# Kernel optimization log

Measured on AMD Instinct MI355X. Metric: run time of the kernel, lower is better.

Reference implementation:

```python
"""One inference step (DEPTH layers) of a hybrid decoder with Hymba-style parallel head groups.

Each layer: RMSNorm -> one combined input projection whose columns are split into
  [q (16 heads x 64) | k (4 kv heads x 64) | v (4 x 64) | conv GLU value (1024) | conv GLU gate (1024)];
  head group A: sliding-window (128) grouped-query attention with learned per-head sinks and
  partial rotary (first 16 of 64 dims, theta 500000), evaluated in banded 128-query blocks;
  head group B: Conformer convolution module (GLU -> causal depthwise conv width 31 -> LayerNorm over
  channels -> swish), whose closing pointwise projection is its rows of the shared output projection;
  concat(group A, group B) -> one output projection -> residual add;
  RMSNorm -> squared-ReLU MLP (4*D_MODEL) -> residual add.  Final RMSNorm.

Inputs:
  x_prompt   (BATCH, SEQ, D_MODEL)        positions 0..SEQ-1
  x_sample   (DEC_BATCH, DEC_SEQ, D_MODEL) positions PAST_LEN..PAST_LEN+DEC_SEQ-1
  cache_k    (DEPTH, DEC_BATCH, min(WINDOW, PAST_LEN), N_KV_HEADS, HEAD_DIM)  rotated keys of the last window positions
  cache_v    (DEPTH, DEC_BATCH, min(WINDOW, PAST_LEN), N_KV_HEADS, HEAD_DIM)
  cache_conv (DEPTH, DEC_BATCH, CONV_W-1, CONV_CH)   last GLU outputs (depthwise conv inputs)
  followed by the weights (leading DEPTH axis).
Output tuple:
  (y_prompt (BATCH, SEQ, D_MODEL),
   y_sample (DEC_BATCH, DEC_SEQ, D_MODEL),
   prompt_k (DEPTH, BATCH, WINDOW, N_KV_HEADS, HEAD_DIM), prompt_v (same),
   prompt_conv (DEPTH, BATCH, CONV_W-1, CONV_CH),
   sample_k (DEPTH, DEC_BATCH, min(WINDOW, PAST_LEN), N_KV_HEADS, HEAD_DIM), sample_v (same),
   sample_conv (DEPTH, DEC_BATCH, CONV_W-1, CONV_CH))
The sample buffers are the updated window / convolution buffers (old rows shifted out, new rows appended).
"""
import jax
import jax.numpy as jnp
from jax import lax

D_MODEL = 2048
BATCH = 16
SEQ = 2048
DEPTH = 1
DEC_BATCH = 128
DEC_SEQ = 1
PAST_LEN = 16384

HEAD_DIM = 64
N_HEADS = 16
N_KV_HEADS = 4
GROUP = N_HEADS // N_KV_HEADS
WINDOW = 128
BLOCK = WINDOW
ROT_DIM = HEAD_DIM // 4
ROPE_THETA = 500000.0
ATTN_SCALE = HEAD_DIM ** -0.5
Q_DIM = N_HEADS * HEAD_DIM
KV_DIM = N_KV_HEADS * HEAD_DIM
CONV_CH = D_MODEL - Q_DIM
CONV_W = 31
MIX_WIDTH = Q_DIM + CONV_CH
IN_DIM = Q_DIM + 2 * KV_DIM + 2 * CONV_CH
D_FF = 4 * D_MODEL
EPS = 1e-5


def _rms_norm(x, g):
    xf = x.astype(jnp.float32)
    y = xf * lax.rsqrt(jnp.mean(xf * xf, axis=-1, keepdims=True) + EPS)
    return (y * g.astype(jnp.float32)).astype(x.dtype)


def _partial_rope(x, pos):
    half = ROT_DIM // 2
    inv_freq = jnp.power(jnp.float32(ROPE_THETA), -jnp.arange(half, dtype=jnp.float32) * 2.0 / ROT_DIM)
    ang = pos.astype(jnp.float32)[:, None] * inv_freq[None, :]
    cos = jnp.cos(ang)[None, :, None, :]
    sin = jnp.sin(ang)[None, :, None, :]
    xr = x[..., :ROT_DIM].astype(jnp.float32)
    x1, x2 = xr[..., :half], xr[..., half:]
    rot = jnp.concatenate([x1 * cos - x2 * sin, x2 * cos + x1 * sin], axis=-1).astype(x.dtype)
    return jnp.concatenate([rot, x[..., ROT_DIM:]], axis=-1)


def _project_in(hn, w_in, b_in, pos):
    n, t, _ = hn.shape
    z = hn @ w_in + b_in
    o1, o2, o3, o4 = Q_DIM, Q_DIM + KV_DIM, Q_DIM + 2 * KV_DIM, Q_DIM + 2 * KV_DIM + CONV_CH
    q = z[..., :o1].reshape(n, t, N_HEADS, HEAD_DIM)
    k = z[..., o1:o2].reshape(n, t, N_KV_HEADS, HEAD_DIM)
    v = z[..., o2:o3].reshape(n, t, N_KV_HEADS, HEAD_DIM)
    u = z[..., o3:o4] * jax.nn.sigmoid(z[..., o4:])
    return _partial_rope(q, pos), _partial_rope(k, pos), v, u


def _sink_softmax(s, mask, sink):
    s = jnp.where(mask, s, -jnp.inf)
    m = jnp.maximum(jnp.max(s, axis=-1, keepdims=True), sink)
    p = jnp.exp(s - m)
    return p / (jnp.sum(p, axis=-1, keepdims=True) + jnp.exp(sink - m))


def _banded_window_attention(q, k, v, sinks):
    n, t = q.shape[:2]
    nb = t // BLOCK
    qb = q.reshape(n, nb, BLOCK, N_KV_HEADS, GROUP, HEAD_DIM)
    kb = k.reshape(n, nb, BLOCK, N_KV_HEADS, HEAD_DIM)
    vb = v.reshape(n, nb, BLOCK, N_KV_HEADS, HEAD_DIM)

    def with_prev(xb):
        prev = jnp.concatenate([jnp.zeros_like(xb[:, :1]), xb[:, :-1]], axis=1)
        return jnp.concatenate([prev, xb], axis=2)

    kk, vv = with_prev(kb), with_prev(vb)
    s = jnp.einsum('bnqhgd,bnshd->bnhgqs', qb, kk, preferred_element_type=jnp.float32) * ATTN_SCALE
    i = jnp.arange(BLOCK)[:, None]
    j = jnp.arange(2 * BLOCK)[None, :]
    rel = i + BLOCK - j
    band = (rel >= 0) & (rel < WINDOW)
    has_prev = (jnp.arange(nb) > 0)[:, None, None] | (j >= BLOCK)[None]
    mask = (band[None] & has_prev)[None, :, None, None]
    sink = sinks.astype(jnp.float32).reshape(1, 1, N_KV_HEADS, GROUP, 1, 1)
    p = _sink_softmax(s, mask, sink)
    o = jnp.einsum('bnhgqs,bnshd->bnqhgd', p.astype(v.dtype), vv)
    return o.reshape(n, t, Q_DIM)


def _window_cache_attention(q, k, v, buf_k, buf_v, sinks):
    n, t = q.shape[:2]
    wb = buf_k.shape[1]
    kk = jnp.concatenate([buf_k.astype(k.dtype), k], axis=1)
    vv = jnp.concatenate([buf_v.astype(v.dtype), v], axis=1)
    qg = q.reshape(n, t, N_KV_HEADS, GROUP, HEAD_DIM)
    s = jnp.einsum('bqhgd,bshd->bhgqs', qg, kk, preferred_element_type=jnp.float32) * ATTN_SCALE
    q_pos = PAST_LEN + jnp.arange(t)
    k_pos = PAST_LEN - wb + jnp.arange(wb + t)
    rel = q_pos[:, None] - k_pos[None, :]
    mask = ((rel >= 0) & (rel < WINDOW))[None, None, None]
    sink = sinks.astype(jnp.float32).reshape(1, N_KV_HEADS, GROUP, 1, 1)
    p = _sink_softmax(s, mask, sink)
    o = jnp.einsum('bhgqs,bshd->bqhgd', p.astype(vv.dtype), vv)
    return o.reshape(n, t, Q_DIM), kk[:, -wb:], vv[:, -wb:]


def _conv_branch(u_ext, conv_w, conv_b, ln_g, ln_b):
    y = lax.conv_general_dilated(
        u_ext, conv_w[:, None, :].astype(u_ext.dtype), window_strides=(1,), padding='VALID',
        dimension_numbers=('NWC', 'WIO', 'NWC'), feature_group_count=u_ext.shape[-1])
    y = (y + conv_b).astype(jnp.float32)
    mu = jnp.mean(y, axis=-1, keepdims=True)
    yc = y - mu
    var = jnp.mean(yc * yc, axis=-1, keepdims=True)
    yn = yc * lax.rsqrt(var + EPS) * ln_g.astype(jnp.float32) + ln_b.astype(jnp.float32)
    return (yn * jax.nn.sigmoid(yn)).astype(u_ext.dtype)


def _merge_and_mlp(h, attn_o, conv_o, w_out, b_out, norm2_g, w_up, w_down):
    h = h + jnp.concatenate([attn_o, conv_o], axis=-1) @ w_out + b_out
    hn = _rms_norm(h, norm2_g)
    return h + jnp.square(jax.nn.relu(hn @ w_up)) @ w_down


def setup_inputs(seed: int = 0) -> dict:
    key = jax.random.key(seed)
    ks = jax.random.split(key, 20)
    f32 = jnp.float32
    wb = min(WINDOW, PAST_LEN)
    nrm = lambda k, shape, scale: jax.random.normal(k, shape, f32) * scale
    return {
        'x_prompt': nrm(ks[0], (BATCH, SEQ, D_MODEL), 1.0),
        'x_sample': nrm(ks[1], (DEC_BATCH, DEC_SEQ, D_MODEL), 1.0),
        'cache_k': nrm(ks[2], (DEPTH, DEC_BATCH, wb, N_KV_HEADS, HEAD_DIM), 1.0),
        'cache_v': nrm(ks[3], (DEPTH, DEC_BATCH, wb, N_KV_HEADS, HEAD_DIM), 1.0),
        'cache_conv': nrm(ks[4], (DEPTH, DEC_BATCH, CONV_W - 1, CONV_CH), 0.5),
        'norm1_g': 1.0 + nrm(ks[5], (DEPTH, D_MODEL), 0.02),
        'w_in': nrm(ks[6], (DEPTH, D_MODEL, IN_DIM), D_MODEL ** -0.5),
        'b_in': nrm(ks[7], (DEPTH, IN_DIM), 0.02),
        'attn_sinks': nrm(ks[8], (DEPTH, N_HEADS), 0.5),
        'conv_w': nrm(ks[9], (DEPTH, CONV_W, CONV_CH), CONV_W ** -0.5),
        'conv_b': nrm(ks[10], (DEPTH, CONV_CH), 0.02),
        'conv_ln_g': 1.0 + nrm(ks[11], (DEPTH, CONV_CH), 0.02),
        'conv_ln_b': nrm(ks[12], (DEPTH, CONV_CH), 0.02),
        'w_out': nrm(ks[13], (DEPTH, MIX_WIDTH, D_MODEL), MIX_WIDTH ** -0.5),
        'b_out': nrm(ks[14], (DEPTH, D_MODEL), 0.02),
        'norm2_g': 1.0 + nrm(ks[15], (DEPTH, D_MODEL), 0.02),
        'w_up': nrm(ks[16], (DEPTH, D_MODEL, D_FF), D_MODEL ** -0.5),
        'w_down': nrm(ks[17], (DEPTH, D_FF, D_MODEL), D_FF ** -0.5),
        'final_norm_g': 1.0 + nrm(ks[18], (D_MODEL,), 0.02),
    }


def reference(x_prompt, x_sample, cache_k, cache_v, cache_conv, norm1_g, w_in, b_in, attn_sinks,
              conv_w, conv_b, conv_ln_g, conv_ln_b, w_out, b_out, norm2_g, w_up, w_down, final_norm_g):
    t_p = x_prompt.shape[1]
    t_s = x_sample.shape[1]
    pos_p = jnp.arange(t_p, dtype=jnp.int32)
    pos_s = PAST_LEN + jnp.arange(t_s, dtype=jnp.int32)
    wp = min(WINDOW, t_p)
    hp, hs = x_prompt, x_sample
    pk, pv, pc, sk, sv, sc = [], [], [], [], [], []
    for l in range(DEPTH):
        q, k, v, u = _project_in(_rms_norm(hp, norm1_g[l]), w_in[l], b_in[l], pos_p)
        a_o = _banded_window_attention(q, k, v, attn_sinks[l])
        c_o = _conv_branch(jnp.pad(u, ((0, 0), (CONV_W - 1, 0), (0, 0))),
                           conv_w[l], conv_b[l], conv_ln_g[l], conv_ln_b[l])
        hp = _merge_and_mlp(hp, a_o, c_o, w_out[l], b_out[l], norm2_g[l], w_up[l], w_down[l])
        pk.append(k[:, -wp:])
        pv.append(v[:, -wp:])
        pc.append(u[:, -(CONV_W - 1):])
        q, k, v, u = _project_in(_rms_norm(hs, norm1_g[l]), w_in[l], b_in[l], pos_s)
        a_o, nk, nv = _window_cache_attention(q, k, v, cache_k[l], cache_v[l], attn_sinks[l])
        u_ext = jnp.concatenate([cache_conv[l].astype(u.dtype), u], axis=1)
        c_o = _conv_branch(u_ext, conv_w[l], conv_b[l], conv_ln_g[l], conv_ln_b[l])
        hs = _merge_and_mlp(hs, a_o, c_o, w_out[l], b_out[l], norm2_g[l], w_up[l], w_down[l])
        sk.append(nk)
        sv.append(nv)
        sc.append(u_ext[:, -(CONV_W - 1):])
    y_prompt = _rms_norm(hp, final_norm_g)
    y_sample = _rms_norm(hs, final_norm_g)
    return (y_prompt, y_sample, jnp.stack(pk), jnp.stack(pv), jnp.stack(pc),
            jnp.stack(sk), jnp.stack(sv), jnp.stack(sc))
```

## Files before the change

kernel.hip:

```cpp
#include <hip/hip_runtime.h>
#include <hip/hip_cooperative_groups.h>
#include <cstdio>
#include <cstdint>
namespace cg = cooperative_groups;

#ifndef PROBE_REP
#define PROBE_REP -1
#endif
#ifndef MK_LAUNCHES
#define MK_LAUNCHES 1
#endif

constexpr int DM = 2048, NBATCH = 16, SEQ = 2048, MP = NBATCH * SEQ, MS = 128, MR = MP + MS, RPAD = 33024;
constexpr int QD = 1024, KVD = 256, CCH = 1024, IN_DIM = 3584, DFF = 8192, CONVW = 31;
constexpr float EPS = 1e-5f;
constexpr float C2 = 0.125f * 1.4426950408889634f;
constexpr float LOG2E = 1.4426950408889634f;
constexpr size_t O_Y = 0, O_PK = 67371008, O_PV = 67895296, O_PC = 68419584, O_SK = 68911104, O_SV = 73105408, O_SC = 77299712;
constexpr size_t MiB = 1u << 20;
constexpr size_t WS_WIN = 0, WS_WOUT = 14 * MiB, WS_WUP = 22 * MiB, WS_WDN = 54 * MiB;
constexpr size_t WS_ROPE = 86 * MiB, WS_BPERM = 86 * MiB + 256 * 1024, WS_ROWSS = 86 * MiB + 512 * 1024, WS_ROWSS2 = 86 * MiB + 768 * 1024;
constexpr size_t WS_PART = 87 * MiB;
constexpr size_t WS_A = 90 * MiB;
constexpr size_t WS_Q = 219 * MiB;
// ... 72 lines not shown
                    if (isS) dst = out + O_SC + ((size_t)((row - MP) * 30 + 29)) * CCH + c;
                    if (dst) { *(f32x4*)dst = o[0]; *(f32x4*)(dst + 4) = o[1]; }
                } else {
                    f32x4 c0, c1, s0, s1;
                    if (dorope) { const float* rp = rope + (size_t)(isP ? t : SEQ) * 16; c0 = *(const f32x4*)rp; c1 = *(const f32x4*)(rp + 4); s0 = *(const f32x4*)(rp + 8); s1 = *(const f32x4*)(rp + 12);
                        if (fq == 0) { s0 = -s0; s1 = -s1; } }
#pragma unroll
                    for (int bj = 0; bj < 2; ++bj) {
                        f32x4 v0 = acc[ai][bj][m][0] + bv[bj][0], v1 = acc[ai][bj][m][1] + bv[bj][1];
                        if (dorope) {
                            f32x4 p0, p1;
#pragma unroll
                            for (int e = 0; e < 4; ++e) { p0[e] = __shfl_xor(v0[e], 16); p1[e] = __shfl_xor(v1[e], 16); }
                            if (fq < 2) { v0 = v0 * c0 + p0 * s0; v1 = v1 * c1 + p1 * s1; }
                        }
                        const int col = bj * HALF + colw;
                        const u32x4 w = pk8(v0, v1);
                        if (pn < 4) {
                            const int qc = pn * 256 + col, hq = qc >> 6, d = qc & 63;
                            *(u32x4*)(Q + (size_t)(b * 16 + hq) * (SEQ * 64) + (size_t)(((((t >> 5) * 4 + (d >> 4)) * 2 + ((d >> 3) & 1)) * 32 + (t & 31)) * 8)) = w; }
                        else {
                            if (pn == 4) {
                                const int kvh = col >> 6, d = col & 63;
                                *(u32x4*)(Kb + (size_t)(b * 4 + kvh) * (SEQ * 64) + (size_t)(((((t >> 5) * 4 + (d >> 4)) * 2 + ((d >> 3) & 1)) * 32 + (t & 31)) * 8)) = w; }
                            else if (isP) {
                                const int kvh = col >> 6, d = col & 63, kb = t >> 5, kap = t & 31;
                                const int i = kap & 3, hh = (kap >> 2) & 1, j = kap >> 3, s = j >> 1, e0 = 4 * (j & 1) + i;
                                bf16_t* vp = Vp + (size_t)(b * 4 + kvh) * (SEQ * 64) + (size_t)((((kb * 2 + (d >> 5)) * 2 + s) * 2 + hh) * 256) + (d & 31) * 8 + e0;
                                vp[0] = (bf16_t)(w.x & 0xffffu); vp[8] = (bf16_t)(w.x >> 16); vp[16] = (bf16_t)(w.y & 0xffffu); vp[24] = (bf16_t)(w.y >> 16);
                                vp[32] = (bf16_t)(w.z & 0xffffu); vp[40] = (bf16_t)(w.z >> 16); vp[48] = (bf16_t)(w.w & 0xffffu); vp[56] = (bf16_t)(w.w >> 16);
                            }
                            float* dst = nullptr;
                            if (isP && t >= SEQ - 128) dst = out + (pn == 4 ? O_PK : O_PV) + ((size_t)(b * 128 + t - (SEQ - 128))) * KVD + col;
                            if (isS) dst = out + (pn == 4 ? O_SK : O_SV) + ((size_t)((row - MP) * 128 + 127)) * KVD + col;
                            if (dst) { *(f32x4*)dst = v0; *(f32x4*)(dst + 4) = v1; }
                        }
                    }
                }
            }
    }
};

struct EpiOut {
    static constexpr bool PERM = true, AFTER_DRAIN = false;
    const float *xp, *bias; bf16_t* HB; float* rowss;
    __device__ __forceinline__ void operator()(const f32x4 (&acc)[2][2][4][2], const Unit& u, int wr, int wc, int fr, int fq) const {
        const int colb = u.pn * BM + wc * 32 + 8 * fq;
        f32x4 bv[2][2];
#pragma unroll
        for (int bj = 0; bj < 2; ++bj)
#pragma unroll
            for (int n = 0; n < 2; ++n) bv[bj][n] = *(const f32x4*)(bias + colb + bj * HALF + 4 * n);
#pragma unroll
        for (int ai = 0; ai < 2; ++ai)
#pragma unroll
            for (int m = 0; m < 4; ++m) {
                const int row = u.pm * BM + ai * HALF + wr * 64 + m * 16 + fr;
                const float* xr = xp + (size_t)row * DM;
                float ss = 0.f;
#pragma unroll
                for (int bj = 0; bj < 2; ++bj) {
                    const int col = colb + bj * HALF;
                    const f32x4 v0 = acc[ai][bj][m][0] + bv[bj][0] + *(const f32x4*)(xr + col), v1 = acc[ai][bj][m][1] + bv[bj][1] + *(const f32x4*)(xr + col + 4);
                    *(u32x4*)(HB + (size_t)row * DM + col) = pk8(v0, v1);
                    ss += sumsq8(v0, v1);
                }
                ss += __shfl_xor(ss, 16); ss += __shfl_xor(ss, 32);
                if (fq == 0) unsafeAtomicAdd(rowss + row, ss);
            }
    }
};

struct EpiUp {
    static constexpr bool PERM = true, AFTER_DRAIN = false;
    bf16_t* ACT; const float* rowss;
    __device__ __forceinline__ void operator()(const f32x4 (&acc)[2][2][4][2], const Unit& u, int wr, int wc, int fr, int fq) const {
        const int colb = u.pn * BM + wc * 32 + 8 * fq;
#pragma unroll
        for (int ai = 0; ai < 2; ++ai)
#pragma unroll
            for (int m = 0; m < 4; ++m) {
                const int row = u.pm * BM + ai * HALF + wr * 64 + m * 16 + fr;
                const float rr = 1.0f / (rowss[row] * (1.0f / DM) + EPS);
#pragma unroll
                for (int bj = 0; bj < 2; ++bj) {
                    f32x4 v0 = acc[ai][bj][m][0], v1 = acc[ai][bj][m][1];
#pragma unroll
                    for (int e = 0; e < 4; ++e) { const float a = fmaxf(v0[e], 0.f), c = fmaxf(v1[e], 0.f); v0[e] = a * a * rr; v1[e] = c * c * rr; }
                    *(u32x4*)(ACT + (size_t)row * DFF + colb + bj * HALF) = pk8(v0, v1);
                }
            }
    }
};

__device__ __forceinline__ f32x4 bfx4_lo(const u32x4& w) { return (f32x4){__uint_as_float(w.x << 16), __uint_as_float(w.x & 0xffff0000u), __uint_as_float(w.y << 16), __uint_as_float(w.y & 0xffff0000u)}; }
__device__ __forceinline__ f32x4 bfx4_hi(const u32x4& w) { return (f32x4){__uint_as_float(w.z << 16), __uint_as_float(w.z & 0xffff0000u), __uint_as_float(w.w << 16), __uint_as_float(w.w & 0xffff0000u)}; }
struct EpiDown {
    static constexpr bool PERM = true, AFTER_DRAIN = false;
    const bf16_t* HB; bf16_t* YB; float* rowss;
    __device__ __forceinline__ void operator()(const f32x4 (&acc)[2][2][4][2], const Unit& u, int wr, int wc, int fr, int fq) const {
        const int colb = u.pn * BM + wc * 32 + 8 * fq;
#pragma unroll
        for (int ai = 0; ai < 2; ++ai)
#pragma unroll
            for (int m = 0; m < 4; ++m) {
                const int row = u.pm * BM + ai * HALF + wr * 64 + m * 16 + fr;
                float ss = 0.f;
#pragma unroll
                for (int bj = 0; bj < 2; ++bj) {
                    const size_t off = (size_t)row * DM + colb + bj * HALF;
                    const u32x4 hw = *(const u32x4*)(HB + off);
                    const f32x4 v0 = acc[ai][bj][m][0] + bfx4_lo(hw), v1 = acc[ai][bj][m][1] + bfx4_hi(hw);
                    *(u32x4*)(YB + off) = pk8(v0, v1);
                    ss += sumsq8(v0, v1);
                }
                ss += __shfl_xor(ss, 16); ss += __shfl_xor(ss, 32);
                if (fq == 0) unsafeAtomicAdd(rowss + row, ss);
            }
    }
};

template <class Epi, class Sched, bool ALIGN_EPI = false, bool SP2 = false>
__device__ __forceinline__ void gemm_phase(PG8_LAS unsigned char* lds, const Gemm g, const Sched& S, const Epi& E) {
    const int tid = threadIdx.x, wid = __builtin_amdgcn_readfirstlane(tid >> 6), lane = tid & 63, wr = wid >> 2, wc = wid & 3, fr = lane & 15, fq = lane >> 4;
    const int K = g.K, nt = K / BK;
    unsigned voffA[2], voffB[2];
#pragma unroll
    for (int i = 0; i < 2; ++i) { int R, C; stage_rc(tid * 16 + i * 8192, R, C); const int Rb = Epi::PERM ? ((R & ~31) + perm32(R & 31)) : R;
        voffA[i] = (unsigned)(R * K + C) * 2u; voffB[i] = (unsigned)(Rb * K + C) * 2u; }
    const size_t kstep = (size_t)(BK * 2);
    const size_t hstep = (size_t)HALF * K * 2;
    const size_t tstep = 2 * hstep;
    const unsigned ldsw = (unsigned)wid * 1024u;
    const int aoff = lds_byte(wr * 64 + fr, fq * 8), boff = lds_byte(wc * 32 + fr, fq * 8);
#define PG8_SA(b, h) (((b) * 2 + (h)) * HTB)
#define PG8_SB(b, h) ((4 + (b) * 2 + (h)) * HTB)
#define PG8_STAGE(bufoff, gbase, voff) do { _Pragma("unroll") for (int _i = 0; _i < 2; ++_i) \
        __builtin_amdgcn_global_load_lds((const unsigned*)((const char*)(gbase) + (voff)[_i]), (PG8_LAS unsigned*)(lds + (bufoff) + ldsw + _i * 8192), 16, 0, 0); } while (0)
#define PG8_LDA(dst, b, h) do { _Pragma("unroll") for (int m = 0; m < 4; ++m) _Pragma("unroll") for (int k = 0; k < 2; ++k) dst[m][k] = *(const PG8_LAS bf16x8*)(lds + PG8_SA(b, h) + aoff + m * 2048 + k * 1024); } while (0)
#define PG8_LDB(dst, b, h) do { _Pragma("unroll") for (int n = 0; n < 2; ++n) _Pragma("unroll") for (int k = 0; k < 2; ++k) dst[n][k] = *(const PG8_LAS bf16x8*)(lds + PG8_SB(b, h) + boff + n * 2048 + k * 1024); } while (0)
#define PG8_MMA(ai, bj, At, Bt) do { __builtin_amdgcn_s_setprio(1); _Pragma("unroll") for (int m = 0; m < 4; ++m) _Pragma("unroll") for (int n = 0; n < 2; ++n) _Pragma("unroll") for (int k = 0; k < 2; ++k) \
        acc[ai][bj][m][n] = __builtin_amdgcn_mfma_f32_16x16x32_bf16(Bt[n][k], At[m][k], acc[ai][bj][m][n], 0, 0, 0); __builtin_amdgcn_s_setprio(0); } while (0)
#define PG8_WAIT_V(n) asm volatile("s_waitcnt vmcnt(" #n ")" ::: "memory")
#define PG8_WAIT_L(n) asm volatile("s_waitcnt lgkmcnt(" #n ")" ::: "memory")
#define PG8_BAR __builtin_amdgcn_s_barrier()
#define PG8_SCHED __builtin_amdgcn_sched_barrier(0)
    Unit cur, nxt; int ui = 0;
    if (!S.next(0, cur)) return;
    f32x4 acc[2][2][4][2];
#pragma unroll
    for (int a = 0; a < 2; ++a)
#pragma unroll
        for (int b = 0; b < 2; ++b)
#pragma unroll
            for (int m = 0; m < 4; ++m)
#pragma unroll
                for (int n = 0; n < 2; ++n) acc[a][b][m][n] = (f32x4){0.f, 0.f, 0.f, 0.f};
    bf16x8 At[4][2], B0[2][2], B1[2][2];
    const char* cA = (const char*)g.A + (size_t)cur.pm * tstep; const char* cB = (const char*)g.Bt + (size_t)cur.pn * tstep;
    S.a_ready(cur);
    if constexpr (SP2) {
        PG8_STAGE(PG8_SB(0, 0), cB, voffB); PG8_STAGE(PG8_SB(0, 1), cB + hstep, voffB); PG8_STAGE(PG8_SA(0, 0), cA, voffA); PG8_STAGE(PG8_SA(0, 1), cA + hstep, voffA);
        if (wr == 1) PG8_BAR;
        PG8_WAIT_V(2); PG8_BAR;
        PG8_STAGE(PG8_SB(1, 0), cB + kstep, voffB); PG8_STAGE(PG8_SA(1, 0), cA + kstep, voffA); PG8_STAGE(PG8_SB(1, 1), cB + hstep + kstep, voffB);
        PG8_WAIT_V(6); PG8_BAR;
    } else {
        PG8_STAGE(PG8_SB(0, 0), cB, voffB); PG8_STAGE(PG8_SA(0, 0), cA, voffA); PG8_STAGE(PG8_SB(0, 1), cB + hstep, voffB); PG8_STAGE(PG8_SA(0, 1), cA + hstep, voffA);
        if (wr == 1) PG8_BAR;
        PG8_WAIT_V(4); PG8_BAR;
        PG8_STAGE(PG8_SB(1, 0), cB + kstep, voffB); PG8_STAGE(PG8_SA(1, 0), cA + kstep, voffA); PG8_STAGE(PG8_SB(1, 1), cB + hstep + kstep, voffB);
// ... 240 lines not shown
#pragma unroll
        for (int jb = 0; jb < 5; ++jb) {
            const bool blk_ok = (kb0 + jb) >= 0;
#pragma unroll
            for (int r = 0; r < 16; ++r) {
                float x = S[jb][r] * C2;
                bool ok = blk_ok;
                if (jb == 0) ok = ok && (crow(r, hi) > r32);
                if (jb == 4) ok = ok && (crow(r, hi) <= r32);
                x = ok ? x : -INFINITY;
                S[jb][r] = x; mx = fmaxf(mx, x);
            }
        }
        mx = fmaxf(mx, __shfl_xor(mx, 32));
        float l = 0.f;
#pragma unroll
        for (int jb = 0; jb < 5; ++jb)
#pragma unroll
            for (int r = 0; r < 16; ++r) { const float pv = __builtin_amdgcn_exp2f(S[jb][r] - mx); S[jb][r] = pv; l += pv; }
        l += __shfl_xor(l, 32);
        l += __builtin_amdgcn_exp2f(sink2 - mx);
        f32x16 o[2];
#pragma unroll
        for (int r = 0; r < 16; ++r) { o[0][r] = 0.f; o[1][r] = 0.f; }
#pragma unroll
        for (int jb = 0; jb < 5; ++jb) {
            const LAS unsigned char* vp = buf + ATT_VOFF + (qsel + jb) * 4096 + lane * 16;
#pragma unroll
            for (int sx = 0; sx < 2; ++sx) {
                v4u pw; pw.x = pk2(S[jb][8 * sx + 0], S[jb][8 * sx + 1]); pw.y = pk2(S[jb][8 * sx + 2], S[jb][8 * sx + 3]); pw.z = pk2(S[jb][8 * sx + 4], S[jb][8 * sx + 5]); pw.w = pk2(S[jb][8 * sx + 6], S[jb][8 * sx + 7]);
                const bf16x8 pf = __builtin_bit_cast(bf16x8, pw);
#pragma unroll
                for (int db = 0; db < 2; ++db) o[db] = MFMA32(pf, *(const LAS bf16x8*)(vp + (db * 2 + sx) * 1024), o[db]);
            }
        }
        if (hi == 0) wsf[r32] = 1.0f / l;
        asm volatile("s_waitcnt lgkmcnt(0)" ::: "memory");
#pragma unroll
        for (int r = 0; r < 16; ++r) { const float li = wsf[crow(r, hi)]; const int q = crow(r, hi);
#pragma unroll
            for (int db = 0; db < 2; ++db) ((LAS bf16*)wst)[q * 64 + db * 32 + r32] = (bf16)(pk2(o[db][r] * li, 0.f) & 0xffffu); }
        asm volatile("s_waitcnt lgkmcnt(0)" ::: "memory");
#pragma unroll
        for (int i = 0; i < 4; ++i) held[i] = *(const LAS v4u*)(wst + (i * 8 + (lane >> 3)) * 128 + (lane & 7) * 16);
        hptr = mix + ((size_t)b * SEQ + qb * 32 + (lane >> 3)) * DM + h * 64 + (lane & 7) * 8;
    }
    if (hptr) {
#pragma unroll
        for (int i = 0; i < 4; ++i) *(v4u*)(hptr + (size_t)(i * 8) * DM) = held[i];
    }
    asm volatile("s_waitcnt vmcnt(0) lgkmcnt(0)" ::: "memory"); __builtin_amdgcn_s_barrier(); asm volatile("" ::: "memory");
}

__device__ __forceinline__ void sample_attn_unit(int sb, int h, const Frame& F, const bf16* Q, bf16* mix, bool docopy) {
    const int lane = F.lane, kvh = h >> 2;
    const float* cache_k = F.in[2]; const float* cache_v = F.in[3];
    float* sk = F.out + O_SK; float* sv = F.out + O_SV;
    const float sink2 = F.in[8][h] * LOG2E;
    const bf16* qrow = Q + (size_t)(MP + sb) * QD + h * 64;
    float sc[2];
#pragma unroll
    for (int half = 0; half < 2; ++half) {
        const int j = lane + 64 * half;
        const float* kr = (j < 127) ? cache_k + ((size_t)(sb * 128 + j + 1) * 4 + kvh) * 64 : sk + ((size_t)(sb * 128 + 127) * 4 + kvh) * 64;
        float* kd = sk + ((size_t)(sb * 128 + j) * 4 + kvh) * 64;
        float dot = 0.f;
#pragma unroll
        for (int d4 = 0; d4 < 16; ++d4) {
            const f32x4 kv = *(const f32x4*)(kr + d4 * 4);
            const v2u qq = *(const v2u*)(qrow + d4 * 4);
            dot += kv.x * bf_lo(qq.x) + kv.y * bf_hi(qq.x) + kv.z * bf_lo(qq.y) + kv.w * bf_hi(qq.y);
            if (docopy && j < 127) *(f32x4*)(kd + d4 * 4) = kv;
        }
        sc[half] = dot * C2;
    }
    const float mx = fmaxf(sink2, wave_max(fmaxf(sc[0], sc[1])));
    const float p0 = __builtin_amdgcn_exp2f(sc[0] - mx), p1 = __builtin_amdgcn_exp2f(sc[1] - mx);
    const float l = wave_sum(p0 + p1) + __builtin_amdgcn_exp2f(sink2 - mx);
    float o = 0.f;
#pragma unroll 16
    for (int j = 0; j < 128; ++j) {
        const float pj = __shfl(j < 64 ? p0 : p1, j & 63);
        const float* vr = (j < 127) ? cache_v + ((size_t)(sb * 128 + j + 1) * 4 + kvh) * 64 : sv + ((size_t)(sb * 128 + 127) * 4 + kvh) * 64;
        const float v = vr[lane];
        o += pj * v;
        if (docopy && j < 127) (sv + ((size_t)(sb * 128 + j) * 4 + kvh) * 64)[lane] = v;
    }
    const float r = o / l;
    const float r2 = __shfl_down(r, 1);
    if ((lane & 1) == 0) *(unsigned*)(mix + (size_t)(MP + sb) * DM + h * 64 + lane) = pk2(r, r2);
}

__device__ __forceinline__ void sample_conv_unit(int sb, const Frame& F, bf16* mix) {
    const int lane = F.lane;
    const float* cc = F.in[4] + (size_t)sb * 30 * CCH; const float* cw = F.in[9];
    float* sc = F.out + O_SC + (size_t)sb * 30 * CCH;
    f32x4 y[4];
    const int cl = lane * 4;
#pragma unroll
    for (int k = 0; k < 4; ++k) { const f32x4 uv = *(const f32x4*)(cc + cl + 256 * k); y[k] = *(const f32x4*)(F.in[10] + cl + 256 * k) + *(const f32x4*)(cw + cl + 256 * k) * uv; }
#pragma unroll 4
    for (int j = 1; j < 30; ++j) {
#pragma unroll
        for (int k = 0; k < 4; ++k) { const int c = cl + 256 * k; const f32x4 uv = *(const f32x4*)(cc + (size_t)j * CCH + c); y[k] += *(const f32x4*)(cw + (size_t)j * CCH + c) * uv; *(f32x4*)(sc + (size_t)(j - 1) * CCH + c) = uv; }
    }
#pragma unroll
    for (int k = 0; k < 4; ++k) { const int c = cl + 256 * k; y[k] += *(const f32x4*)(cw + (size_t)30 * CCH + c) * *(const f32x4*)(sc + (size_t)29 * CCH + c); }
    float s = 0.f;
#pragma unroll
    for (int k = 0; k < 4; ++k) s += (y[k].x + y[k].y) + (y[k].z + y[k].w);
    const float mu = wave_sum(s) * (1.0f / CCH);
    float q = 0.f;
#pragma unroll
    for (int k = 0; k < 4; ++k) { y[k] = y[k] - mu; q += (y[k].x * y[k].x + y[k].y * y[k].y) + (y[k].z * y[k].z + y[k].w * y[k].w); }
    const float rstd = 1.0f / sqrtf(wave_sum(q) * (1.0f / CCH) + EPS);
#pragma unroll
    for (int k = 0; k < 4; ++k) {
        const int c = lane * 4 + 256 * k;
        const f32x4 g = *(const f32x4*)(F.in[11] + c), bb = *(const f32x4*)(F.in[12] + c);
        f32x4 yn = y[k] * rstd * g + bb;
#pragma unroll
        for (int e = 0; e < 4; ++e) yn[e] = yn[e] * __builtin_amdgcn_rcpf(1.0f + __expf(-yn[e]));
        *(v2u*)(mix + (size_t)(MP + sb) * DM + QD + c) = (v2u){pk2(yn.x, yn.y), pk2(yn.z, yn.w)};
    }
}

typedef float f32x2 __attribute__((ext_vector_type(2)));
__device__ __forceinline__ void conv_prompt_unit(int b, int t0, const Frame& F, const bf16* U, bf16* mix, const f32x2 (&w)[CONVW], f32x2 cb, f32x2 lg, f32x2 lb) {
    const int c0 = 2 * F.tid;
    LAS float* red = (LAS float*)(F.lds + RING_OFF);
    const bf16* ub = U + (size_t)b * SEQ * CCH + c0;
    f32x2 win[38];
#pragma unroll
    for (int i = 0; i < 30; ++i) { const int t = t0 - 30 + i; const unsigned x = (t >= 0) ? *(const unsigned*)(ub + (size_t)t * CCH) : 0u; win[i] = (f32x2){bf_lo(x), bf_hi(x)}; }
    unsigned nx[8];
#pragma unroll
    for (int r = 0; r < 8; ++r) nx[r] = *(const unsigned*)(ub + (size_t)(t0 + r) * CCH);
    const int lane = F.lane;
    for (int bt = 0; bt < 16; ++bt) {
        const int tb = t0 + bt * 8;
#pragma unroll
        for (int r = 0; r < 8; ++r) win[30 + r] = (f32x2){bf_lo(nx[r]), bf_hi(nx[r])};
        if (bt + 1 < 16) {
// ... 7 lines not shown
#pragma unroll
            for (int j = 0; j < CONVW; ++j) a += w[j] * win[r + j];
            y[r] = a; const f32x2 a2 = a * a; st[2 * r] = a.x + a.y; st[2 * r + 1] = a2.x + a2.y;
        }
        { const bool b5 = lane & 32, b4 = lane & 16, b3 = lane & 8, b2 = lane & 4;
          float s8[8], s4[4], s2[2], s1;
#pragma unroll
          for (int k = 0; k < 8; ++k) { const float snd = b5 ? st[k] : st[k + 8], kp = b5 ? st[k + 8] : st[k]; s8[k] = kp + __shfl_xor(snd, 32); }
#pragma unroll
          for (int k = 0; k < 4; ++k) { const float snd = b4 ? s8[k] : s8[k + 4], kp = b4 ? s8[k + 4] : s8[k]; s4[k] = kp + __shfl_xor(snd, 16); }
#pragma unroll
          for (int k = 0; k < 2; ++k) { const float snd = b3 ? s4[k] : s4[k + 2], kp = b3 ? s4[k + 2] : s4[k]; s2[k] = kp + __shfl_xor(snd, 8); }
          { const float snd = b2 ? s2[0] : s2[1], kp = b2 ? s2[1] : s2[0]; s1 = kp + __shfl_xor(snd, 4); }
          s1 += __shfl_xor(s1, 2); s1 += __shfl_xor(s1, 1);
          LAS float* rb = red + (bt & 1) * 128;
          if ((lane & 3) == 0) rb[F.wave * 16 + (lane >> 2)] = s1;
          asm volatile("s_waitcnt lgkmcnt(0)" ::: "memory"); __builtin_amdgcn_s_barrier(); asm volatile("" ::: "memory");
          f32x4 t4[4];
#pragma unroll
          for (int k = 0; k < 4; ++k) t4[k] = *(const LAS f32x4*)(rb + 4 * k);
#pragma unroll
          for (int wv = 1; wv < 8; ++wv)
#pragma unroll
              for (int k = 0; k < 4; ++k) t4[k] += *(const LAS f32x4*)(rb + wv * 16 + 4 * k);
#pragma unroll
          for (int k = 0; k < 16; ++k) st[k] = t4[k >> 2][k & 3];
        }
#pragma unroll
        for (int r = 0; r < 8; ++r) {
            const float mu = st[2 * r] * (1.0f / CCH), var = fmaxf(st[2 * r + 1] * (1.0f / CCH) - mu * mu, 0.f), rstd = __builtin_amdgcn_rsqf(var + EPS);
            f32x2 a = (y[r] - mu) * (lg * rstd) + lb;
            a.x = a.x * __builtin_amdgcn_rcpf(1.0f + __expf(-a.x)); a.y = a.y * __builtin_amdgcn_rcpf(1.0f + __expf(-a.y));
            *(unsigned*)(mix + ((size_t)b * SEQ + tb + r) * DM + QD + c0) = pk2(a.x, a.y);
        }
#pragma unroll
        for (int i = 0; i < 30; ++i) win[i] = win[i + 8];
    }
    asm volatile("s_waitcnt lgkmcnt(0)" ::: "memory"); __builtin_amdgcn_s_barrier(); asm volatile("" ::: "memory");
}

__device__ __forceinline__ void p2_mixers(Frame& F, int mask) {
    const bf16* Q = (const bf16*)(F.ws + WS_Q); const bf16* Kb = (const bf16*)(F.ws + WS_K); const bf16* Vp = (const bf16*)(F.ws + WS_V); const bf16* U = (const bf16*)(F.ws + WS_U);
    bf16* mix = (bf16*)(F.ws + WS_A);
    if (mask & 1) {
        const int c0 = 2 * F.tid;
        f32x2 w[CONVW];
#pragma unroll
        for (int j = 0; j < CONVW; ++j) w[j] = *(const f32x2*)(F.in[9] + (size_t)j * CCH + c0);
        const f32x2 cb = *(const f32x2*)(F.in[10] + c0), lg = *(const f32x2*)(F.in[11] + c0), lb = *(const f32x2*)(F.in[12] + c0);
        for (int unit = blockIdx.x; unit < NBATCH * 16; unit += F.G) conv_prompt_unit(unit >> 4, (unit & 15) * 128, F, U, mix, w, cb, lg, lb);
    }
    const int gw = blockIdx.x * NWAVES + F.wave, NGW = F.G * NWAVES;
    if (mask & 2) attn_phase(F, Q, Kb, Vp, mix);
    if (mask & 4) for (int su = gw; su < MS * 16; su += NGW) { const int sb = su >> 4, h = su & 15; sample_attn_unit(sb, h, F, Q, mix, (h & 3) == 0); }
    if ((mask & 8) && F.wave == 7) for (int su = blockIdx.x; su < MS; su += F.G) sample_conv_unit(su, F, mix);
}


#define MFMA16(a, b, c) __builtin_amdgcn_mfma_f32_16x16x32_bf16((a), (b), (c), 0, 0, 0)
template <int NT, int BS>
__device__ __forceinline__ void skinny_wave(const bf16* A, int lda, const bf16* Bt, int ldb, const int (&brow)[NT], int k0, int klen, int R0, int lane, f32x4 (&acc)[NT]) {
    const int fr = lane & 15, fq = lane >> 4;
    const bf16* ap = A + (size_t)(R0 + fr) * lda + k0 + fq * 8;
    const bf16* bp[NT];
#pragma unroll
    for (int t = 0; t < NT; ++t) { bp[t] = Bt + (size_t)(brow[t] + fr) * ldb + k0 + fq * 8; acc[t] = (f32x4){0.f, 0.f, 0.f, 0.f}; }
    bf16x8 a[2][BS], bb[2][NT][BS];
#define SK_LOAD(buf, kk) do { _Pragma("unroll") for (int i_ = 0; i_ < BS; ++i_) { a[buf][i_] = *(const bf16x8*)(ap + (kk) + 32 * i_); \
        _Pragma("unroll") for (int t_ = 0; t_ < NT; ++t_) bb[buf][t_][i_] = *(const bf16x8*)(bp[t_] + (kk) + 32 * i_); } } while (0)
#define SK_MMA(buf) do { _Pragma("unroll") for (int i_ = 0; i_ < BS; ++i_) _Pragma("unroll") for (int t_ = 0; t_ < NT; ++t_) acc[t_] = MFMA16(a[buf][i_], bb[buf][t_][i_], acc[t_]); } while (0)
    const int bstep = 32 * BS, nb = klen / bstep;
    SK_LOAD(0, 0);
    for (int kb = 0; kb < nb; kb += 2) {
        SK_LOAD(1, (kb + 1) * bstep); SCHED_BAR(); SK_MMA(0); SCHED_BAR();
        const int nk = (kb + 2 < nb) ? (kb + 2) * bstep : 0;
        SK_LOAD(0, nk); SCHED_BAR(); SK_MMA(1); SCHED_BAR();
    }
#undef SK_LOAD
#undef SK_MMA
}
__device__ __forceinline__ bf16 f2bf1(float v) { return (bf16)(pk2(v, 0.f) & 0xffffu); }

__device__ __forceinline__ void p1_sample(Frame& F) {
    const bf16* XN = (const bf16*)(F.ws + WS_A); const bf16* Win = (const bf16*)(F.ws + WS_WIN);
    const float* bperm = (const float*)(F.ws + WS_BPERM); const float* ropeS = (const float*)(F.ws + WS_ROPE) + (size_t)SEQ * 16;
    bf16* Q = (bf16*)(F.ws + WS_Q);
    const int lane = F.lane, fr = lane & 15, fq = lane >> 4, R0 = MP + 16 * F.wave;
    for (int job = blockIdx.x; job < 160; job += F.G) {
        if (job < 96) {
            const int zc0 = (job < 80) ? job * 16 : 1280 + (job - 80) * 16;
            const int brow[1] = {zc0}; f32x4 acc[1];
            skinny_wave<1, 8>(XN, DM, Win, DM, brow, 0, DM, R0, lane, acc);
            const float bias = bperm[zc0 + fr];
            const bool rope = (job < 80) && ((job & 3) == 0);
            const float rc = ropeS[fr & 7], rs = ropeS[8 + (fr & 7)];
#pragma unroll
            for (int i = 0; i < 4; ++i) {
                const int sb = 16 * F.wave + 4 * fq + i;
                float v = acc[0][i] + bias;
                if (rope) { const float p = __shfl_xor(v, 8); v = (fr < 8) ? v * rc - p * rs : v * rc + p * rs; }
                if (job < 64) Q[(size_t)(MP + sb) * QD + zc0 + fr] = f2bf1(v);
                else if (job < 80) F.out[O_SK + ((size_t)sb * 128 + 127) * KVD + (zc0 - 1024) + fr] = v;
                else F.out[O_SV + ((size_t)sb * 128 + 127) * KVD + (zc0 - 1280) + fr] = v;
            }
        } else {
            const int c0 = (job - 96) * 16, r0 = 1536 + (c0 >> 7) * 256 + (c0 & 127);
            const int brow[2] = {r0, r0 + 128}; f32x4 acc[2];
// ... 12 lines not shown
    const bf16* mix = (const bf16*)(F.ws + WS_A); const bf16* Wout = (const bf16*)(F.ws + WS_WOUT); bf16* HB = (bf16*)(F.ws + WS_HB);
    float* rowss = (float*)(F.ws + WS_ROWSS);
    const int lane = F.lane, fr = lane & 15, fq = lane >> 4, R0 = MP + 16 * F.wave;
    for (int job = blockIdx.x; job < 128; job += F.G) {
        const int brow[1] = {job * 16}; f32x4 acc[1];
        skinny_wave<1, 8>(mix, DM, Wout, DM, brow, 0, DM, R0, lane, acc);
        const int col = job * 16 + fr; const float bias = F.in[14][col];
#pragma unroll
        for (int i = 0; i < 4; ++i) {
            const int sb = 16 * F.wave + 4 * fq + i;
            const float v = acc[0][i] + bias + F.in[1][(size_t)sb * DM + col];
            HB[(size_t)(MP + sb) * DM + col] = f2bf1(v);
            float ss = v * v; ss += __shfl_xor(ss, 1); ss += __shfl_xor(ss, 2); ss += __shfl_xor(ss, 4); ss += __shfl_xor(ss, 8);
            if (fr == 0) unsafeAtomicAdd(rowss + MP + sb, ss);
        }
    }
}
__device__ __forceinline__ void p4_sample(Frame& F) {
    const bf16* HB = (const bf16*)(F.ws + WS_HB); const bf16* Wup = (const bf16*)(F.ws + WS_WUP); bf16* ACT = (bf16*)(F.ws + WS_ACT);
    const float* rowss = (const float*)(F.ws + WS_ROWSS);
    const int lane = F.lane, fr = lane & 15, fq = lane >> 4, R0 = MP + 16 * F.wave;
    for (int job = blockIdx.x; job < 256; job += F.G) {
        const int brow[2] = {job * 32, job * 32 + 16}; f32x4 acc[2];
        skinny_wave<2, 4>(HB, DM, Wup, DM, brow, 0, DM, R0, lane, acc);
#pragma unroll
        for (int i = 0; i < 4; ++i) {
            const int sb = 16 * F.wave + 4 * fq + i;
            const float rr = 1.0f / (rowss[MP + sb] * (1.0f / DM) + EPS);
#pragma unroll
            for (int t = 0; t < 2; ++t) { const float a = fmaxf(acc[t][i], 0.f); ACT[(size_t)(MP + sb) * DFF + brow[t] + fr] = f2bf1(a * a * rr); }
        }
    }
}
__device__ __forceinline__ void p5_sample(Frame& F) {
    const bf16* ACT = (const bf16*)(F.ws + WS_ACT); const bf16* Wdn = (const bf16*)(F.ws + WS_WDN); float* part = (float*)(F.ws + WS_PART);
    const int lane = F.lane, fr = lane & 15, fq = lane >> 4, R0 = MP + 16 * F.wave;
    for (int job = blockIdx.x; job < 256; job += F.G) {
        const int ct = job & 127, kh = job >> 7;
        const int brow[1] = {ct * 16}; f32x4 acc[1];
        skinny_wave<1, 8>(ACT, DFF, Wdn, DFF, brow, kh * (DFF / 2), DFF / 2, R0, lane, acc);
#pragma unroll
        for (int i = 0; i < 4; ++i) { const int sb = 16 * F.wave + 4 * fq + i; part[((size_t)kh * MS + sb) * DM + ct * 16 + fr] = acc[0][i]; }
    }
}

__device__ __forceinline__ void p6_final(Frame& F) {
    const int gw = blockIdx.x * NWAVES + F.wave, NGW = F.G * NWAVES;
    const float* rs2 = (const float*)(F.ws + WS_ROWSS2); const float* gf = F.in[18];
    const bf16* YB = (const bf16*)(F.ws + WS_A); const bf16* HB = (const bf16*)(F.ws + WS_HB);
    {
        f32x4 g[8];
#pragma unroll
        for (int j = 0; j < 4; ++j) { g[2 * j] = *(const f32x4*)(gf + (j * 64 + F.lane) * 8); g[2 * j + 1] = *(const f32x4*)(gf + (j * 64 + F.lane) * 8 + 4); }
        for (int m = gw; m < MP; m += NGW) {
            const float r = 1.0f / sqrtf(rs2[m] * (1.0f / DM) + EPS);
            const v4u* yr = (const v4u*)(YB + (size_t)m * DM) + F.lane;
            float* orow = F.out + (size_t)m * DM + F.lane * 8;
            v4u yv[4];
#pragma unroll
            for (int j = 0; j < 4; ++j) yv[j] = yr[64 * j];
#pragma unroll
            for (int j = 0; j < 4; ++j) {
                const f32x4 a = (f32x4){bf_lo(yv[j].x), bf_hi(yv[j].x), bf_lo(yv[j].y), bf_hi(yv[j].y)}, c = (f32x4){bf_lo(yv[j].z), bf_hi(yv[j].z), bf_lo(yv[j].w), bf_hi(yv[j].w)};
                *(f32x4*)(orow + j * 512) = a * r * g[2 * j]; *(f32x4*)(orow + j * 512 + 4) = c * r * g[2 * j + 1];
            }
        }
    }
    for (int sb = NGW - 1 - gw; sb < MS; sb += NGW) {
        f32x4* xr = (f32x4*)(F.out + (size_t)(MP + sb) * DM) + F.lane;
        const v2u* hr = (const v2u*)(HB + (size_t)(MP + sb) * DM) + F.lane;
        const f32x4* p0 = (const f32x4*)((const float*)(F.ws + WS_PART) + (size_t)sb * DM) + F.lane;
        const f32x4* p1 = (const f32x4*)((const float*)(F.ws + WS_PART) + (size_t)(MS + sb) * DM) + F.lane;
        f32x4 v[8]; float s = 0.f;
#pragma unroll
        for (int j = 0; j < 8; ++j) { const v2u hh = hr[64 * j]; v[j] = (f32x4){bf_lo(hh.x), bf_hi(hh.x), bf_lo(hh.y), bf_hi(hh.y)} + p0[64 * j] + p1[64 * j]; s += (v[j].x * v[j].x + v[j].y * v[j].y) + (v[j].z * v[j].z + v[j].w * v[j].w); }
        const float r = 1.0f / sqrtf(wave_sum(s) * (1.0f / DM) + EPS);
#pragma unroll
        for (int j = 0; j < 8; ++j) xr[64 * j] = v[j] * r * *((const f32x4*)gf + F.lane + 64 * j);
    }
}

constexpr int NPHASE = 7;
struct Args { const float* in[19]; float* out; unsigned char* ws; int ph_lo, ph_hi, p2mask, pad; };
__global__ void __launch_bounds__(NWAVES * 64, 2) mk_fwd(Args args) {
    extern __shared__ __attribute__((aligned(16))) unsigned char lds[];
    Frame F;
    F.lds = (LAS unsigned char*)lds;
    F.tid = threadIdx.x; F.lane = F.tid & 63; F.wave = __builtin_amdgcn_readfirstlane(F.tid >> 6); F.G = gridDim.x;
#pragma unroll
    for (int i = 0; i < 19; ++i) F.in[i] = args.in[i];
    F.out = args.out; F.ws = args.ws;
    const int lo = args.ph_lo, hi = args.ph_hi;
#define IN(k) (lo <= (k) && (k) < hi)
#define SEAM(k) do { if (IN(k) && IN((k) + 1)) { cg::this_grid().sync(); } } while (0)
    bf16* Win = (bf16*)(F.ws + WS_WIN); bf16* Wout = (bf16*)(F.ws + WS_WOUT); bf16* Wup = (bf16*)(F.ws + WS_WUP); bf16* Wdn = (bf16*)(F.ws + WS_WDN);
    bf16* XA = (bf16*)(F.ws + WS_A); bf16* HB = (bf16*)(F.ws + WS_HB); bf16* ACT = (bf16*)(F.ws + WS_ACT);
    float* rowss = (float*)(F.ws + WS_ROWSS); float* rowss2 = (float*)(F.ws + WS_ROWSS2);

    if (IN(0)) { p0_prologue(F); }
    SEAM(0);
    if (IN(1)) {
        pg8::Gemm g{XA, Win, MP, IN_DIM, DM}; pg8::StaticOrder S; S.init(MP, IN_DIM, F.G, (int)blockIdx.x);
        pg8::EpiIn E{(bf16*)(F.ws + WS_Q), (bf16*)(F.ws + WS_K), (bf16*)(F.ws + WS_V), (bf16*)(F.ws + WS_U), (const float*)(F.ws + WS_BPERM), (const float*)(F.ws + WS_ROPE), F.out};
        pg8::gemm_phase<pg8::EpiIn, pg8::StaticOrder, true, true>(F.lds + RING_OFF, g, S, E);
        p1_sample(F);
    }
    SEAM(1);
    if (IN(2)) { p2_mixers(F, args.p2mask); }
    SEAM(2);
    if (IN(3)) {
        pg8::Gemm g{XA, Wout, MP, DM, DM}; pg8::StaticOrder S; S.init(MP, DM, F.G, (int)blockIdx.x);
        pg8::EpiOut E{F.in[0], F.in[14], HB, rowss};
        pg8::gemm_phase<pg8::EpiOut, pg8::StaticOrder, true, true>(F.lds + RING_OFF, g, S, E);
        p3_sample(F);
    }
    SEAM(3);
    if (IN(4)) {
// ... 48 lines not shown
```

Baseline: 2.998 ms.

## Batch epilogue loads, restructure decode attention per KV head, unroll final norm

The GEMM epilogues (out-proj, up, down) now issue all residual, rowss and HB loads up front behind a sched_barrier, so global-load latency overlaps instead of being paid per row. Decode sliding-window attention is reorganised so one wave handles a whole KV head (4 query heads): each K/V row is read once, with vectorised lane-split dot products and shuffle reductions, and it runs only on waves 5-6. The final RMSNorm loop processes two rows per iteration to raise memory-level parallelism. These changes add register pressure and concentrate decode attention on fewer waves, which could leave it as a load-imbalanced tail.

```diff
diff --git a/kernel.hip b/kernel.hip
--- a/kernel.hip
+++ b/kernel.hip
@@ -148,22 +148,29 @@
 #pragma unroll
             for (int n = 0; n < 2; ++n) bv[bj][n] = *(const f32x4*)(bias + colb + bj * HALF + 4 * n);
 #pragma unroll
-        for (int ai = 0; ai < 2; ++ai)
-#pragma unroll
-            for (int m = 0; m < 4; ++m) {
+        for (int am = 0; am < 4; ++am) {
+            const int ai = am >> 1, mb = (am & 1) * 2;
+            f32x4 xv[4][2][2];
+#pragma unroll
+            for (int m = mb; m < mb + 2; ++m) { const float* xr = xp + (size_t)(u.pm * BM + ai * HALF + wr * 64 + m * 16 + fr) * DM + colb;
+#pragma unroll
+                for (int bj = 0; bj < 2; ++bj) { xv[m][bj][0] = *(const f32x4*)(xr + bj * HALF); xv[m][bj][1] = *(const f32x4*)(xr + bj * HALF + 4); } }
+            __builtin_amdgcn_sched_barrier(0);
+#pragma unroll
+            for (int m = mb; m < mb + 2; ++m) {
                 const int row = u.pm * BM + ai * HALF + wr * 64 + m * 16 + fr;
-                const float* xr = xp + (size_t)row * DM;
                 float ss = 0.f;
 #pragma unroll
                 for (int bj = 0; bj < 2; ++bj) {
                     const int col = colb + bj * HALF;
-                    const f32x4 v0 = acc[ai][bj][m][0] + bv[bj][0] + *(const f32x4*)(xr + col), v1 = acc[ai][bj][m][1] + bv[bj][1] + *(const f32x4*)(xr + col + 4);
+                    const f32x4 v0 = acc[ai][bj][m][0] + bv[bj][0] + xv[m][bj][0], v1 = acc[ai][bj][m][1] + bv[bj][1] + xv[m][bj][1];
                     *(u32x4*)(HB + (size_t)row * DM + col) = pk8(v0, v1);
                     ss += sumsq8(v0, v1);
                 }
                 ss += __shfl_xor(ss, 16); ss += __shfl_xor(ss, 32);
                 if (fq == 0) unsafeAtomicAdd(rowss + row, ss);
             }
+        }
     }
 };
 
@@ -172,12 +179,18 @@
     bf16_t* ACT; const float* rowss;
     __device__ __forceinline__ void operator()(const f32x4 (&acc)[2][2][4][2], const Unit& u, int wr, int wc, int fr, int fq) const {
         const int colb = u.pn * BM + wc * 32 + 8 * fq;
+        float rs[2][4];
+#pragma unroll
+        for (int ai = 0; ai < 2; ++ai)
+#pragma unroll
+            for (int m = 0; m < 4; ++m) rs[ai][m] = rowss[u.pm * BM + ai * HALF + wr * 64 + m * 16 + fr];
+        __builtin_amdgcn_sched_barrier(0);
 #pragma unroll
         for (int ai = 0; ai < 2; ++ai)
 #pragma unroll
             for (int m = 0; m < 4; ++m) {
                 const int row = u.pm * BM + ai * HALF + wr * 64 + m * 16 + fr;
-                const float rr = 1.0f / (rowss[row] * (1.0f / DM) + EPS);
+                const float rr = 1.0f / (rs[ai][m] * (1.0f / DM) + EPS);
 #pragma unroll
                 for (int bj = 0; bj < 2; ++bj) {
                     f32x4 v0 = acc[ai][bj][m][0], v1 = acc[ai][bj][m][1];
@@ -197,7 +210,13 @@
     __device__ __forceinline__ void operator()(const f32x4 (&acc)[2][2][4][2], const Unit& u, int wr, int wc, int fr, int fq) const {
         const int colb = u.pn * BM + wc * 32 + 8 * fq;
 #pragma unroll
-        for (int ai = 0; ai < 2; ++ai)
+        for (int ai = 0; ai < 2; ++ai) {
+            u32x4 hwv[2][4][2];
+#pragma unroll
+            for (int m = 0; m < 4; ++m)
+#pragma unroll
+                for (int bj = 0; bj < 2; ++bj) hwv[ai][m][bj] = *(const u32x4*)(HB + (size_t)(u.pm * BM + ai * HALF + wr * 64 + m * 16 + fr) * DM + colb + bj * HALF);
+            __builtin_amdgcn_sched_barrier(0);
 #pragma unroll
             for (int m = 0; m < 4; ++m) {
                 const int row = u.pm * BM + ai * HALF + wr * 64 + m * 16 + fr;
@@ -205,7 +224,7 @@
 #pragma unroll
                 for (int bj = 0; bj < 2; ++bj) {
                     const size_t off = (size_t)row * DM + colb + bj * HALF;
-                    const u32x4 hw = *(const u32x4*)(HB + off);
+                    const u32x4 hw = hwv[ai][m][bj];
                     const f32x4 v0 = acc[ai][bj][m][0] + bfx4_lo(hw), v1 = acc[ai][bj][m][1] + bfx4_hi(hw);
                     *(u32x4*)(YB + off) = pk8(v0, v1);
                     ss += sumsq8(v0, v1);
@@ -213,6 +232,7 @@
                 ss += __shfl_xor(ss, 16); ss += __shfl_xor(ss, 32);
                 if (fq == 0) unsafeAtomicAdd(rowss + row, ss);
             }
+        }
     }
 };
 
@@ -559,43 +579,73 @@
     asm volatile("s_waitcnt vmcnt(0) lgkmcnt(0)" ::: "memory"); __builtin_amdgcn_s_barrier(); asm volatile("" ::: "memory");
 }
 
-__device__ __forceinline__ void sample_attn_unit(int sb, int h, const Frame& F, const bf16* Q, bf16* mix, bool docopy) {
-    const int lane = F.lane, kvh = h >> 2;
+__device__ __forceinline__ void sample_attn_unit(int sb, int kvh, const Frame& F, const bf16* Q, bf16* mix) {
+    const int lane = F.lane, ks = lane >> 4, dq = lane & 15;
     const float* cache_k = F.in[2]; const float* cache_v = F.in[3];
     float* sk = F.out + O_SK; float* sv = F.out + O_SV;
-    const float sink2 = F.in[8][h] * LOG2E;
-    const bf16* qrow = Q + (size_t)(MP + sb) * QD + h * 64;
-    float sc[2];
-#pragma unroll
-    for (int half = 0; half < 2; ++half) {
-        const int j = lane + 64 * half;
-        const float* kr = (j < 127) ? cache_k + ((size_t)(sb * 128 + j + 1) * 4 + kvh) * 64 : sk + ((size_t)(sb * 128 + 127) * 4 + kvh) * 64;
-        float* kd = sk + ((size_t)(sb * 128 + j) * 4 + kvh) * 64;
-        float dot = 0.f;
-#pragma unroll
-        for (int d4 = 0; d4 < 16; ++d4) {
-            const f32x4 kv = *(const f32x4*)(kr + d4 * 4);
-            const v2u qq = *(const v2u*)(qrow + d4 * 4);
-            dot += kv.x * bf_lo(qq.x) + kv.y * bf_hi(qq.x) + kv.z * bf_lo(qq.y) + kv.w * bf_hi(qq.y);
-            if (docopy && j < 127) *(f32x4*)(kd + d4 * 4) = kv;
-        }
-        sc[half] = dot * C2;
-    }
-    const float mx = fmaxf(sink2, wave_max(fmaxf(sc[0], sc[1])));
-    const float p0 = __builtin_amdgcn_exp2f(sc[0] - mx), p1 = __builtin_amdgcn_exp2f(sc[1] - mx);
-    const float l = wave_sum(p0 + p1) + __builtin_amdgcn_exp2f(sink2 - mx);
-    float o = 0.f;
-#pragma unroll 16
-    for (int j = 0; j < 128; ++j) {
-        const float pj = __shfl(j < 64 ? p0 : p1, j & 63);
-        const float* vr = (j < 127) ? cache_v + ((size_t)(sb * 128 + j + 1) * 4 + kvh) * 64 : sv + ((size_t)(sb * 128 + 127) * 4 + kvh) * 64;
-        const float v = vr[lane];
-        o += pj * v;
-        if (docopy && j < 127) (sv + ((size_t)(sb * 128 + j) * 4 + kvh) * 64)[lane] = v;
-    }
-    const float r = o / l;
-    const float r2 = __shfl_down(r, 1);
-    if ((lane & 1) == 0) *(unsigned*)(mix + (size_t)(MP + sb) * DM + h * 64 + lane) = pk2(r, r2);
+    f32x4 qv[4]; float sink2[4];
+#pragma unroll
+    for (int g = 0; g < 4; ++g) { const v2u qq = *(const v2u*)(Q + (size_t)(MP + sb) * QD + (kvh * 4 + g) * 64 + dq * 4);
+        qv[g] = (f32x4){bf_lo(qq.x), bf_hi(qq.x), bf_lo(qq.y), bf_hi(qq.y)}; sink2[g] = F.in[8][kvh * 4 + g] * LOG2E; }
+    float sc[4][2];
+#pragma unroll
+    for (int g = 0; g < 4; ++g) { sc[g][0] = 0.f; sc[g][1] = 0.f; }
+#pragma unroll
+    for (int slot = 0; slot < 2; ++slot) {
+#pragma unroll 1
+        for (int half = 0; half < 2; ++half) {
+            f32x4 kv[8];
+#pragma unroll
+            for (int ii = 0; ii < 8; ++ii) { const int j = 4 * (slot * 16 + half * 8 + ii) + ks;
+                const float* kr = (j < 127) ? cache_k + ((size_t)(sb * 128 + j + 1) * 4 + kvh) * 64 : sk + ((size_t)(sb * 128 + 127) * 4 + kvh) * 64;
+                kv[ii] = *(const f32x4*)(kr + dq * 4); }
+#pragma unroll
+            for (int ii = 0; ii < 8; ++ii) { const int j = 4 * (slot * 16 + half * 8 + ii) + ks;
+                if (j < 127) *(f32x4*)(sk + ((size_t)(sb * 128 + j) * 4 + kvh) * 64 + dq * 4) = kv[ii];
+#pragma unroll
+                for (int g = 0; g < 4; ++g) {
+                    float d = (kv[ii].x * qv[g].x + kv[ii].y * qv[g].y) + (kv[ii].z * qv[g].z + kv[ii].w * qv[g].w);
+                    d += __shfl_xor(d, 1); d += __shfl_xor(d, 2); d += __shfl_xor(d, 4); d += __shfl_xor(d, 8);
+                    sc[g][slot] = (dq == half * 8 + ii) ? d * C2 : sc[g][slot];
+                }
+            }
+        }
+    }
+    float pr[4][2], linv[4];
+#pragma unroll
+    for (int g = 0; g < 4; ++g) {
+        const float mx = fmaxf(sink2[g], wave_max(fmaxf(sc[g][0], sc[g][1])));
+        pr[g][0] = __builtin_amdgcn_exp2f(sc[g][0] - mx); pr[g][1] = __builtin_amdgcn_exp2f(sc[g][1] - mx);
+        linv[g] = 1.0f / (wave_sum(pr[g][0] + pr[g][1]) + __builtin_amdgcn_exp2f(sink2[g] - mx));
+    }
+    f32x4 oacc[4];
+#pragma unroll
+    for (int g = 0; g < 4; ++g) oacc[g] = (f32x4){0.f, 0.f, 0.f, 0.f};
+#pragma unroll
+    for (int slot = 0; slot < 2; ++slot) {
+#pragma unroll 1
+        for (int half = 0; half < 2; ++half) {
+            f32x4 vv[8];
+#pragma unroll
+            for (int ii = 0; ii < 8; ++ii) { const int j = 4 * (slot * 16 + half * 8 + ii) + ks;
+                const float* vr = (j < 127) ? cache_v + ((size_t)(sb * 128 + j + 1) * 4 + kvh) * 64 : sv + ((size_t)(sb * 128 + 127) * 4 + kvh) * 64;
+                vv[ii] = *(const f32x4*)(vr + dq * 4); }
+#pragma unroll
+            for (int ii = 0; ii < 8; ++ii) { const int j = 4 * (slot * 16 + half * 8 + ii) + ks;
+                if (j < 127) *(f32x4*)(sv + ((size_t)(sb * 128 + j) * 4 + kvh) * 64 + dq * 4) = vv[ii];
+#pragma unroll
+                for (int g = 0; g < 4; ++g) { const float pj = __shfl(pr[g][slot], (lane & 48) | (half * 8 + ii)); oacc[g] += vv[ii] * pj; }
+            }
+        }
+    }
+#pragma unroll
+    for (int g = 0; g < 4; ++g)
+#pragma unroll
+        for (int e = 0; e < 4; ++e) { float t = oacc[g][e]; t += __shfl_xor(t, 16); t += __shfl_xor(t, 32); oacc[g][e] = t * linv[g]; }
+    f32x4 o = oacc[0];
+#pragma unroll
+    for (int g = 1; g < 4; ++g) o = (ks == g) ? oacc[g] : o;
+    *(v2u*)(mix + (size_t)(MP + sb) * DM + (kvh * 4 + ks) * 64 + dq * 4) = (v2u){pk2(o.x, o.y), pk2(o.z, o.w)};
 }
 
 __device__ __forceinline__ void sample_conv_unit(int sb, const Frame& F, bf16* mix) {
@@ -709,7 +759,7 @@
     }
     const int gw = blockIdx.x * NWAVES + F.wave, NGW = F.G * NWAVES;
     if (mask & 2) attn_phase(F, Q, Kb, Vp, mix);
-    if (mask & 4) for (int su = gw; su < MS * 16; su += NGW) { const int sb = su >> 4, h = su & 15; sample_attn_unit(sb, h, F, Q, mix, (h & 3) == 0); }
+    if ((mask & 4) && F.wave >= 5 && F.wave < 7) for (int su = blockIdx.x * 2 + (F.wave - 5); su < MS * 4; su += F.G * 2) sample_attn_unit(su >> 2, su & 3, F, Q, mix);
     if ((mask & 8) && F.wave == 7) for (int su = blockIdx.x; su < MS; su += F.G) sample_conv_unit(su, F, mix);
 }
 
@@ -828,17 +878,20 @@
         f32x4 g[8];
 #pragma unroll
         for (int j = 0; j < 4; ++j) { g[2 * j] = *(const f32x4*)(gf + (j * 64 + F.lane) * 8); g[2 * j + 1] = *(const f32x4*)(gf + (j * 64 + F.lane) * 8 + 4); }
-        for (int m = gw; m < MP; m += NGW) {
-            const float r = 1.0f / sqrtf(rs2[m] * (1.0f / DM) + EPS);
-            const v4u* yr = (const v4u*)(YB + (size_t)m * DM) + F.lane;
-            float* orow = F.out + (size_t)m * DM + F.lane * 8;
-            v4u yv[4];
-#pragma unroll
-            for (int j = 0; j < 4; ++j) yv[j] = yr[64 * j];
+        for (int m = gw; m < MP; m += 2 * NGW) {
+            const int mB = (m + NGW < MP) ? m + NGW : m;
+            const float rA = 1.0f / sqrtf(rs2[m] * (1.0f / DM) + EPS), rB = 1.0f / sqrtf(rs2[mB] * (1.0f / DM) + EPS);
+            const v4u* yA = (const v4u*)(YB + (size_t)m * DM) + F.lane; const v4u* yB = (const v4u*)(YB + (size_t)mB * DM) + F.lane;
+            float* oA = F.out + (size_t)m * DM + F.lane * 8; float* oB = F.out + (size_t)mB * DM + F.lane * 8;
+            v4u ya[4], yb[4];
+#pragma unroll
+            for (int j = 0; j < 4; ++j) { ya[j] = yA[64 * j]; yb[j] = yB[64 * j]; }
 #pragma unroll
             for (int j = 0; j < 4; ++j) {
-                const f32x4 a = (f32x4){bf_lo(yv[j].x), bf_hi(yv[j].x), bf_lo(yv[j].y), bf_hi(yv[j].y)}, c = (f32x4){bf_lo(yv[j].z), bf_hi(yv[j].z), bf_lo(yv[j].w), bf_hi(yv[j].w)};
-                *(f32x4*)(orow + j * 512) = a * r * g[2 * j]; *(f32x4*)(orow + j * 512 + 4) = c * r * g[2 * j + 1];
+                { const f32x4 a = (f32x4){bf_lo(ya[j].x), bf_hi(ya[j].x), bf_lo(ya[j].y), bf_hi(ya[j].y)}, c = (f32x4){bf_lo(ya[j].z), bf_hi(ya[j].z), bf_lo(ya[j].w), bf_hi(ya[j].w)};
+                  *(f32x4*)(oA + j * 512) = a * rA * g[2 * j]; *(f32x4*)(oA + j * 512 + 4) = c * rA * g[2 * j + 1]; }
+                if (mB != m) { const f32x4 a = (f32x4){bf_lo(yb[j].x), bf_hi(yb[j].x), bf_lo(yb[j].y), bf_hi(yb[j].y)}, c = (f32x4){bf_lo(yb[j].z), bf_hi(yb[j].z), bf_lo(yb[j].w), bf_hi(yb[j].w)};
+                  *(f32x4*)(oB + j * 512) = a * rB * g[2 * j]; *(f32x4*)(oB + j * 512 + 4) = c * rB * g[2 * j + 1]; }
             }
         }
     }
```

Result: no change. 2.970 ms (-0.9%).
